# Kernel tuning notes

Measured on AMD Instinct MI355X. Metric: run time of the kernel, lower is better.

The kernel has to match this reference:

```python
"""Hybrid chunk-causal encoder trunk: DEPTH layers, each with parallel head groups (Hymba-style).

Each layer:
  h = RMSNorm(x)
  one combined input projection h @ w_in -> columns partitioned into
    group A (chunked gMLP spatial gating, 4 groups x 128 ch): u, v
    group B (differential attention, 4 heads): q (2 x 64 per head), k (2 x 64), v (128)
  A: u*(W_s RMSNorm(v) + b), W_s is 128x128 per group, block-lower-triangular at CHUNK granularity
  B: (softmax(q1 k1^T) - lambda softmax(q2 k2^T)) v, QK-norm, NoPE, chunk-causal mask, 128-query blocks
  per-group output RMSNorm, concat over groups, one output projection, residual add
  h = RMSNorm(x); gated MLP with causal depthwise conv (width 3) on the gate branch; residual add

Inputs: x (BATCH, SEQ, D_MODEL) float32 plus per-layer parameters stacked on a leading DEPTH axis.
Output: (BATCH, SEQ, D_MODEL).
"""
import math
import jax, jax.numpy as jnp
from jax import lax

D_MODEL = 1024
BATCH = 16
SEQ = 2048
DEPTH = 4

CHUNK = 64
MIX_WIDTH = D_MODEL
A_WIDTH = MIX_WIDTH // 2
B_WIDTH = MIX_WIDTH - A_WIDTH
A_HEADS = 4
A_HEAD_DIM = A_WIDTH // A_HEADS
SPATIAL_CHUNK = 128
DIFF_HEADS = 4
DIFF_HEAD_DIM = B_WIDTH // (2 * DIFF_HEADS)
Q_BLOCK = 128
D_FF = 2816
CONV_WIDTH = 3
EPS = 1e-6
IN_WIDTH = 2 * A_WIDTH + 3 * B_WIDTH


def rms_norm(x, w):
    xf = x.astype(jnp.float32)
    y = xf * lax.rsqrt(jnp.mean(xf * xf, axis=-1, keepdims=True) + EPS)
    return (y * w.astype(jnp.float32)).astype(x.dtype)


def chunk_causal_mask(q_pos, k_pos):
    return (k_pos[None, :] // CHUNK) <= (q_pos[:, None] // CHUNK)


def spatial_gating_unit(u, v, v_norm_w, w_s, b_s):
    bsz, seq, heads, dh = v.shape
    v = rms_norm(v, v_norm_w)
    n_chunks = seq // SPATIAL_CHUNK
    pos = jnp.arange(SPATIAL_CHUNK)
    mask = chunk_causal_mask(pos, pos)
    w = jnp.where(mask[None], w_s, jnp.zeros_like(w_s)).astype(v.dtype)
    vc = v.reshape(bsz, n_chunks, SPATIAL_CHUNK, heads, dh)
    mixed = jnp.einsum('hij,bnjhd->bnihd', w, vc) + b_s.T.astype(v.dtype)[None, None, :, :, None]
    return u * mixed.reshape(bsz, seq, heads, dh)


def diff_attention(q, k, v, lam):
    seq = q.shape[1]
    scale = DIFF_HEAD_DIM ** -0.5
    outs = []
    for qb in range(seq // Q_BLOCK):
        start, end = qb * Q_BLOCK, (qb + 1) * Q_BLOCK
        q_blk = q[:, start:end].astype(jnp.float32)
        k_blk = k[:, :end].astype(jnp.float32)
        s = jnp.einsum('bihcd,bjhcd->bhcij', q_blk, k_blk) * scale
        mask = chunk_causal_mask(jnp.arange(start, end), jnp.arange(end))
        s = jnp.where(mask, s, -jnp.inf)
        p = jax.nn.softmax(s, axis=-1)
        a = p[:, :, 0] - lam * p[:, :, 1]
        outs.append(jnp.einsum('bhij,bjhe->bihe', a, v[:, :end].astype(jnp.float32)))
    return jnp.concatenate(outs, axis=1).astype(v.dtype)


def causal_depthwise_conv(g, w, b):
    seq = g.shape[1]
    gp = jnp.pad(g, ((0, 0), (CONV_WIDTH - 1, 0), (0, 0)))
    out = b.astype(g.dtype)
    for tap in range(CONV_WIDTH):
        out = out + w[tap].astype(g.dtype) * gp[:, tap:tap + seq]
    return out


def hybrid_layer(x, layer_idx, norm_attn_w, w_in, gmlp_v_norm_w, spatial_w, spatial_b,
                 gmlp_out_norm_w, q_norm_w, k_norm_w, lambda_q1, lambda_k1, lambda_q2,
                 lambda_k2, diff_out_norm_w, w_out, norm_ffn_w, w_gate, w_up, conv_w,
                 conv_b, w_down):
    bsz, seq, _ = x.shape
    h = rms_norm(x, norm_attn_w)
    proj = h @ w_in
    splits = [A_WIDTH, 2 * A_WIDTH, 2 * A_WIDTH + B_WIDTH, 2 * A_WIDTH + 2 * B_WIDTH]
    a_u, a_v, b_q, b_k, b_v = jnp.split(proj, splits, axis=-1)

    a_u = jax.nn.gelu(a_u, approximate=False).reshape(bsz, seq, A_HEADS, A_HEAD_DIM)
    a_v = jax.nn.gelu(a_v, approximate=False).reshape(bsz, seq, A_HEADS, A_HEAD_DIM)
    a_out = spatial_gating_unit(a_u, a_v, gmlp_v_norm_w, spatial_w, spatial_b)
    a_out = rms_norm(a_out, gmlp_out_norm_w).reshape(bsz, seq, A_WIDTH)

    q = rms_norm(b_q.reshape(bsz, seq, DIFF_HEADS, 2, DIFF_HEAD_DIM), q_norm_w)
    k = rms_norm(b_k.reshape(bsz, seq, DIFF_HEADS, 2, DIFF_HEAD_DIM), k_norm_w)
    v = b_v.reshape(bsz, seq, DIFF_HEADS, 2 * DIFF_HEAD_DIM)
    lambda_init = 0.8 - 0.6 * math.exp(-0.3 * (layer_idx + 1))
    lam = (jnp.exp(jnp.sum(lambda_q1.astype(jnp.float32) * lambda_k1.astype(jnp.float32)))
           - jnp.exp(jnp.sum(lambda_q2.astype(jnp.float32) * lambda_k2.astype(jnp.float32)))
           + lambda_init)
    o = diff_attention(q, k, v, lam)
    b_out = (rms_norm(o, diff_out_norm_w) * (1.0 - lambda_init)).reshape(bsz, seq, B_WIDTH)

    x = x + jnp.concatenate([a_out, b_out], axis=-1) @ w_out

    h = rms_norm(x, norm_ffn_w)
    g = causal_depthwise_conv(h @ w_gate, conv_w, conv_b)
    f = jax.nn.silu(g) * (h @ w_up)
    return x + f @ w_down


def setup_inputs(seed: int = 0) -> dict:
    key = jax.random.key(seed)
    ks = jax.random.split(key, 20)
    f32 = jnp.float32
    L = DEPTH
    res_scale = (2 * DEPTH) ** -0.5

    def nrm(k, shape, scale):
        return jax.random.normal(k, shape, f32) * scale

    return {
        "x": nrm(ks[0], (BATCH, SEQ, D_MODEL), 1.0),
        "norm_attn_w": 1.0 + nrm(ks[1], (L, D_MODEL), 0.02),
        "w_in": nrm(ks[2], (L, D_MODEL, IN_WIDTH), D_MODEL ** -0.5),
        "gmlp_v_norm_w": 1.0 + nrm(ks[3], (L, A_HEADS, A_HEAD_DIM), 0.02),
        "spatial_w": nrm(ks[4], (L, A_HEADS, SPATIAL_CHUNK, SPATIAL_CHUNK), SPATIAL_CHUNK ** -0.5),
        "spatial_b": 1.0 + nrm(ks[5], (L, A_HEADS, SPATIAL_CHUNK), 0.02),
        "gmlp_out_norm_w": 1.0 + nrm(ks[6], (L, A_HEADS, A_HEAD_DIM), 0.02),
        "q_norm_w": 1.0 + nrm(ks[7], (L, DIFF_HEAD_DIM), 0.02),
        "k_norm_w": 1.0 + nrm(ks[8], (L, DIFF_HEAD_DIM), 0.02),
        "lambda_q1": nrm(ks[9], (L, DIFF_HEAD_DIM), 0.1),
        "lambda_k1": nrm(ks[10], (L, DIFF_HEAD_DIM), 0.1),
        "lambda_q2": nrm(ks[11], (L, DIFF_HEAD_DIM), 0.1),
        "lambda_k2": nrm(ks[12], (L, DIFF_HEAD_DIM), 0.1),
        "diff_out_norm_w": 1.0 + nrm(ks[13], (L, 2 * DIFF_HEAD_DIM), 0.02),
        "w_out": nrm(ks[14], (L, MIX_WIDTH, D_MODEL), MIX_WIDTH ** -0.5 * res_scale),
        "norm_ffn_w": 1.0 + nrm(ks[15], (L, D_MODEL), 0.02),
        "w_gate": nrm(ks[16], (L, D_MODEL, D_FF), D_MODEL ** -0.5),
        "w_up": nrm(ks[17], (L, D_MODEL, D_FF), D_MODEL ** -0.5),
        "conv_w": nrm(ks[18], (L, CONV_WIDTH, D_FF), CONV_WIDTH ** -0.5),
        "conv_b": nrm(jax.random.fold_in(ks[18], 1), (L, D_FF), 0.02),
        "w_down": nrm(ks[19], (L, D_FF, D_MODEL), D_FF ** -0.5 * res_scale),
    }


def reference(x, norm_attn_w, w_in, gmlp_v_norm_w, spatial_w, spatial_b, gmlp_out_norm_w,
              q_norm_w, k_norm_w, lambda_q1, lambda_k1, lambda_q2, lambda_k2,
              diff_out_norm_w, w_out, norm_ffn_w, w_gate, w_up, conv_w, conv_b, w_down):
    for layer in range(DEPTH):
        x = hybrid_layer(
            x, layer, norm_attn_w[layer], w_in[layer], gmlp_v_norm_w[layer], spatial_w[layer],
            spatial_b[layer], gmlp_out_norm_w[layer], q_norm_w[layer], k_norm_w[layer],
            lambda_q1[layer], lambda_k1[layer], lambda_q2[layer], lambda_k2[layer],
            diff_out_norm_w[layer], w_out[layer], norm_ffn_w[layer], w_gate[layer], w_up[layer],
            conv_w[layer], conv_b[layer], w_down[layer])
    return x
```

## Files before the change

### kernel.hip

```cpp
#include <hip/hip_runtime.h>
#include <hip/hip_cooperative_groups.h>
#include <cstdio>
#include <cmath>
#include <cstring>

typedef unsigned short bf16_t;
#define DI __device__ __forceinline__

constexpr int T_TOK = 32768, DM = 1024, SEQ = 2048, DFF = 2816, INW = 2560, NLAYER = 4;
constexpr float EPS = 1e-6f;
constexpr float QSCALE = 0.125f * 1.4426950408889634f;

constexpr size_t MiB = 1024ull * 1024ull;
constexpr size_t OFF_XB = 0;
constexpr size_t OFF_R = 64 * MiB;
constexpr size_t OFF_U = OFF_R, OFF_Q = OFF_R + 32 * MiB, OFF_KB = OFF_R + 64 * MiB, OFF_GVT = OFF_R + 96 * MiB, OFF_VT = OFF_R + 128 * MiB, OFF_MIX = OFF_R + 160 * MiB;
constexpr size_t OFF_F = OFF_R, OFF_GB = OFF_R + 176 * MiB, OFF_PB = OFF_R + 188 * MiB, OFF_UB = OFF_R + 200 * MiB;
constexpr size_t OFF_W = 288 * MiB, W_STRIDE = 24 * MiB;
constexpr size_t WO_IN = 0, WO_OUT = 5 * MiB, WO_GU = 7 * MiB, WO_DN = 18 * MiB, WO_SP = 23 * MiB + 512 * 1024;
constexpr size_t OFF_SS1 = 384 * MiB, OFF_SS2 = OFF_SS1 + 256 * 1024, OFF_SSV = OFF_SS2 + 256 * 1024;
constexpr size_t OFF_BAR = 385 * MiB + 512 * 1024;
constexpr size_t OFF_TMP1 = 386 * MiB, OFF_TMP2 = 418 * MiB;

DI int tid_opaque() { int t = threadIdx.x; asm volatile("" : "+v"(t)); return t; }
// ... 86 lines not shown
            PG8_LDB(B0, 0, 0); PG8_SCHED; PG8_LDA(At, 0, 0); PG8_STAGE(PG8_SA(1, 1), a1 + hstep, voffA);
            PG8_WAIT_L(8); PG8_BAR; PG8_WAIT_L(0); PG8_MMA(0, 0, At, B0); PG8_BAR; PG8_SCHED;
            PG8_LDB(B1, 0, 1); PG8_STAGE(PG8_SB(0, 0), b2, voffB);
            PG8_BAR; PG8_WAIT_L(0); PG8_MMA(0, 1, At, B1); PG8_BAR;
            PG8_LDA(At, 0, 1); PG8_STAGE(PG8_SA(0, 0), a2, voffA);
            PG8_BAR; PG8_WAIT_L(0); PG8_MMA(1, 0, At, B0); PG8_BAR; PG8_SCHED;
            PG8_STAGE(PG8_SB(0, 1), b2 + hstep, voffB);
            PG8_WAIT_V(6); PG8_BAR; PG8_MMA(1, 1, At, B1); PG8_BAR;
            PG8_LDB(B0, 1, 0); PG8_SCHED; PG8_LDA(At, 1, 0); PG8_STAGE(PG8_SA(0, 1), a2 + hstep, voffA);
            PG8_WAIT_L(8); PG8_BAR; PG8_WAIT_L(0); PG8_MMA(0, 0, At, B0); PG8_BAR; PG8_SCHED;
            PG8_LDB(B1, 1, 1); PG8_STAGE(PG8_SB(1, 0), b3, voffB);
            PG8_BAR; PG8_WAIT_L(0); PG8_MMA(0, 1, At, B1); PG8_BAR;
            PG8_LDA(At, 1, 1); PG8_STAGE(PG8_SA(1, 0), a3, voffA);
            PG8_BAR; PG8_WAIT_L(0); PG8_MMA(1, 0, At, B0); PG8_BAR; PG8_SCHED;
            PG8_STAGE(PG8_SB(1, 1), b3 + hstep, voffB);
            PG8_WAIT_V(6); PG8_BAR; PG8_MMA(1, 1, At, B1); PG8_BAR;
        }
        if constexpr (!Epi::AFTER_DRAIN) { if (!Epi::TWICE || (ui & 1)) E(acc, cur, wr, wc, fr, fq); S.done(cur); }
        if (!has_next) break;
#pragma unroll
        for (int a = 0; a < 2; ++a)
#pragma unroll
            for (int b = 0; b < 2; ++b)
#pragma unroll
                for (int m = 0; m < 4; ++m)
#pragma unroll
                    for (int n = 0; n < 2; ++n) acc[a][b][m][n] = (f32x4){0.f, 0.f, 0.f, 0.f};
        cur = nxt; cA = nA; cB = nB; ++ui;
    }
    PG8_WAIT_V(0);
    if (wr == 0) PG8_BAR;
    PG8_BAR;
    if constexpr (Epi::AFTER_DRAIN) { E.fused(acc, cur, wr, wc, fr, fq, lds, wid, lane); S.done(cur); }
#undef PG8_SA
#undef PG8_SB
#undef PG8_STAGE
#undef PG8_LDA
#undef PG8_LDB
#undef PG8_MMA
#undef PG8_WAIT_V
#undef PG8_WAIT_L
#undef PG8_BAR
#undef PG8_SCHED
}
}

namespace cg = cooperative_groups;
using pg8::f32x4; using pg8::bf16x8; using pg8::Unit;
typedef unsigned u32x2_t __attribute__((ext_vector_type(2)));
typedef unsigned u32x4_t __attribute__((ext_vector_type(4)));
typedef float f32x16 __attribute__((ext_vector_type(16)));
typedef float f32x2_t __attribute__((ext_vector_type(2)));
#define LAS PG8_LAS
constexpr int LDS_BYTES = 131072 + 16;
#ifndef EN_MASK
#define EN_MASK 0x7f
#endif
#ifndef PROBE_EPI_ACE
#define PROBE_EPI_ACE 0
#endif
#ifndef PROBE_EPI_D
#define PROBE_EPI_D 0
#endif
#ifndef PROBE_SYNC
#define PROBE_SYNC 0
#endif
#ifndef PROBE_MASK
#define PROBE_MASK 0x00
#endif

DI unsigned pk2(float lo, float hi) { unsigned r; asm volatile("s_nop 0\n\tv_cvt_pk_bf16_f32 %0, %1, %2\n\ts_nop 1" : "=v"(r) : "v"(lo), "v"(hi)); return r; }
DI float bflo(unsigned w) { return __uint_as_float(w << 16); }
DI float bfhi(unsigned w) { return __uint_as_float(w & 0xffff0000u); }
DI float gelu1(float v) {
  const float av = fabsf(v), t = __builtin_amdgcn_rcpf(av * 0.2316418882f + 1.0f);
  float q = t * 0.5307027145f + (-0.7265760135f); q = q * t + 0.7107068705f; q = q * t + (-0.142248368f); q = q * t + 0.127414796f; q = q * t;
  const float e = __builtin_amdgcn_exp2f((v * v) * (-0.72134752044f));
  const float m = v * (q * e);
  return v < 0.f ? m : v - m;
}
DI float dpp_ror1(float v) { return __builtin_bit_cast(float, __builtin_amdgcn_update_dpp(0, __builtin_bit_cast(int, v), 0x121, 0xf, 0xf, false)); }
DI float dpp_ror2(float v) { return __builtin_bit_cast(float, __builtin_amdgcn_update_dpp(0, __builtin_bit_cast(int, v), 0x122, 0xf, 0xf, false)); }
typedef unsigned long long u64;
DI float fx2f(u64 v) { return (float)v * (1.0f / 1048576.0f); }
DI u64 f2fx(float v) { return (u64)(v * 1048576.0f + 0.5f); }
DI void fx_add(u64* p, float v) { __hip_atomic_fetch_add(p, f2fx(v), __ATOMIC_RELAXED, __HIP_MEMORY_SCOPE_AGENT); }
DI float rs1024(u64 ss) { return rsqrtf(fx2f(ss) * (1.0f / 1024.0f) + EPS); }

struct MParams { const float* in[21]; float* out; unsigned char* ws; int ph_lo, ph_hi; };
struct LP {
  const float *norm_attn_w, *w_in, *v_norm_w, *sp_w, *sp_b, *out_norm_w, *q_norm_w, *k_norm_w, *lq1, *lk1, *lq2, *lk2, *diff_norm_w, *w_out, *norm_ffn_w, *w_gate, *w_up, *conv_w, *conv_b, *w_down;
  float lambda_init;
  const bf16_t *WinT, *WoutT, *WguT, *WdT, *Wsp;
};
DI LP make_lp(const MParams& p, int l) {
  LP L;
  L.norm_attn_w = p.in[1] + (size_t)l * DM; L.w_in = p.in[2] + (size_t)l * DM * INW; L.v_norm_w = p.in[3] + (size_t)l * 512; L.sp_w = p.in[4] + (size_t)l * 65536; L.sp_b = p.in[5] + (size_t)l * 512;
  L.out_norm_w = p.in[6] + (size_t)l * 512; L.q_norm_w = p.in[7] + (size_t)l * 64; L.k_norm_w = p.in[8] + (size_t)l * 64; L.lq1 = p.in[9] + (size_t)l * 64; L.lk1 = p.in[10] + (size_t)l * 64;
  L.lq2 = p.in[11] + (size_t)l * 64; L.lk2 = p.in[12] + (size_t)l * 64; L.diff_norm_w = p.in[13] + (size_t)l * 128; L.w_out = p.in[14] + (size_t)l * DM * DM; L.norm_ffn_w = p.in[15] + (size_t)l * DM;
  L.w_gate = p.in[16] + (size_t)l * DM * DFF; L.w_up = p.in[17] + (size_t)l * DM * DFF; L.conv_w = p.in[18] + (size_t)l * 3 * DFF; L.conv_b = p.in[19] + (size_t)l * DFF; L.w_down = p.in[20] + (size_t)l * DFF * DM;
  L.lambda_init = 0.8f - 0.6f * expf(-0.3f * (float)(l + 1));
  const unsigned char* wb = p.ws + OFF_W + (size_t)l * W_STRIDE;
  L.WinT = (const bf16_t*)(wb + WO_IN); L.WoutT = (const bf16_t*)(wb + WO_OUT); L.WguT = (const bf16_t*)(wb + WO_GU); L.WdT = (const bf16_t*)(wb + WO_DN); L.Wsp = (const bf16_t*)(wb + WO_SP);
  return L;
}
DI float lam_of(const LP& lp) {
  const int lane = threadIdx.x & 63;
// ... 183 lines not shown
    }
  }
};
struct EpiD {
  static constexpr bool PERM = false, AFTER_DRAIN = false, TWICE = (PROBE_EPI_D != 0);
  const u64* SS2; const float *cw, *cb; bf16_t* F; float *GB, *PB, *UB;
  DI void operator()(const f32x4 (&acc)[2][2][4][2], const Unit& u, int wr, int wc, int fr, int fq) const {
    const int cbase = u.pn * 128 + wc * 32 + 8 * fq;
    const int rb0 = u.pm * 256 + wr * 64;
    u64 rsv[8]; f32x4 w0[2], w1[2], w2[2], bb[2];
#pragma unroll
    for (int g = 0; g < 8; ++g) rsv[g] = SS2[rb0 + (g >> 2) * 128 + (g & 3) * 16 + fr];
#pragma unroll
    for (int n = 0; n < 2; ++n) { w0[n] = *(const f32x4*)(cw + cbase + 4 * n); w1[n] = *(const f32x4*)(cw + DFF + cbase + 4 * n); w2[n] = *(const f32x4*)(cw + 2 * DFF + cbase + 4 * n); bb[n] = *(const f32x4*)(cb + cbase + 4 * n); }
#pragma unroll
    for (int ai = 0; ai < 2; ++ai) {
      const int rb = rb0 + ai * 128, bd = rb >> 6;
      float rs[4];
#pragma unroll
      for (int m = 0; m < 4; ++m) rs[m] = rs1024(rsv[ai * 4 + m]);
      unsigned fo[4][4];
#pragma unroll
      for (int n = 0; n < 2; ++n) {
        const int cn = cbase + 4 * n;
        f32x4 pg, ug, gg; float fv[4][4];
#pragma unroll
        for (int e = 0; e < 4; ++e) {
          float G[4], r1[4], r2[4];
#pragma unroll
          for (int m = 0; m < 4; ++m) { G[m] = acc[ai][0][m][n][e] * rs[m]; r1[m] = dpp_ror1(G[m]); r2[m] = dpp_ror2(G[m]); }
#pragma unroll
          for (int m = 0; m < 4; ++m) {
            const float p1 = (fr >= 1) ? r1[m] : (m > 0 ? r1[m > 0 ? m - 1 : 0] : 0.f);
            const float p2 = (fr >= 2) ? r2[m] : (m > 0 ? r2[m > 0 ? m - 1 : 0] : 0.f);
            const float g = w2[n][e] * G[m] + w1[n][e] * p1 + w0[n][e] * p2 + bb[n][e];
            const float uv = acc[ai][1][m][n][e] * rs[m];
            if (m == 0) { pg[e] = g; ug[e] = uv; }
            if (m == 3) gg[e] = G[3];
            fv[m][e] = g * __builtin_amdgcn_rcpf(1.0f + __expf(-g)) * uv;
          }
        }
#pragma unroll
        for (int m = 0; m < 4; ++m) { fo[m][2 * n] = pk2(fv[m][0], fv[m][1]); fo[m][2 * n + 1] = pk2(fv[m][2], fv[m][3]); }
        if (fr < 2) { *(f32x4*)(PB + (size_t)(bd * 2 + fr) * DFF + cn) = pg; *(f32x4*)(UB + (size_t)(bd * 2 + fr) * DFF + cn) = ug; }
        if (fr >= 14) { *(f32x4*)(GB + (size_t)(bd * 2 + fr - 14) * DFF + cn) = gg; }
      }
#pragma unroll
      for (int m = 0; m < 4; ++m) {
        if (!(m == 0 && fr < 2)) { u32x4_t w; w.x = fo[m][0]; w.y = fo[m][1]; w.z = fo[m][2]; w.w = fo[m][3]; *(u32x4_t*)(F + (size_t)(rb + 16 * m + fr) * DFF + cbase) = w; }
      }
    }
  }
};
DI void fixup_phase(const LP& lp, unsigned char* ws) {
  const float *GB = (const float*)(ws + OFF_GB), *PB = (const float*)(ws + OFF_PB), *UB = (const float*)(ws + OFF_UB); bf16_t* F = (bf16_t*)(ws + OFF_F);
  const int gtid = blockIdx.x * 512 + tid_opaque(), gsz = gridDim.x * 512;
  for (int w = gtid; w < 512 * 2 * 704; w += gsz) {
    const int c = (w % 704) * 4, j = (w / 704) & 1, bd = w / 1408;
    f32x4 g = *(const f32x4*)(PB + (size_t)(bd * 2 + j) * DFF + c);
    if (bd & 31) { const f32x4 gm1 = *(const f32x4*)(GB + (size_t)((bd - 1) * 2 + 1) * DFF + c); const f32x4 w0 = *(const f32x4*)(lp.conv_w + c);
      if (j == 0) { const f32x4 gm2 = *(const f32x4*)(GB + (size_t)((bd - 1) * 2) * DFF + c); const f32x4 w1 = *(const f32x4*)(lp.conv_w + DFF + c); g += w1 * gm1 + w0 * gm2; }
      else g += w0 * gm1; }
    const f32x4 uv = *(const f32x4*)(UB + (size_t)(bd * 2 + j) * DFF + c); float f[4];
#pragma unroll
    for (int e = 0; e < 4; ++e) f[e] = g[e] * __builtin_amdgcn_rcpf(1.0f + __expf(-g[e])) * uv[e];
    u32x2_t o; o.x = pk2(f[0], f[1]); o.y = pk2(f[2], f[3]);
    *(u32x2_t*)(F + (size_t)(bd * 64 + j) * DFF + c) = o;
  }
}

DI void spatial_phase(const LP& lp, unsigned char* ws, LAS unsigned char* lds) {
  const bf16_t *U = (const bf16_t*)(ws + OFF_U), *GVT = (const bf16_t*)(ws + OFF_GVT); const u64* SSV = (const u64*)(ws + OFF_SSV); bf16_t* MIX = (bf16_t*)(ws + OFF_MIX);
  LAS float* sr = (LAS float*)lds;
  const int tid = tid_opaque(), lane = tid & 63, w = __builtin_amdgcn_readfirstlane(tid >> 6), l15 = lane & 15, kq = lane >> 4;
  for (int it = blockIdx.x; it < 1024; it += gridDim.x) {
    const int h = it & 3, tok0 = (it >> 2) * 128;
    if (tid < 128) sr[tid] = rsqrtf(fx2f(SSV[(size_t)(tok0 + tid) * 4 + h]) * (1.0f / 128.0f) + EPS);
    __syncthreads();
    const int i0 = 16 * w, nks = (w < 4) ? 2 : 4, irow = tok0 + i0 + l15;
    bf16x8 yf[4];
#pragma unroll
    for (int ks = 0; ks < 4; ++ks) {
      u32x4_t o = (u32x4_t){0u, 0u, 0u, 0u};
      if (ks < nks) { const u32x4_t raw = *(const u32x4_t*)(lp.Wsp + (size_t)(h * 128 + i0 + l15) * 128 + ks * 32 + kq * 8);
        const LAS float* s = sr + ks * 32 + kq * 8;
        o.x = pk2(bflo(raw.x) * s[0], bfhi(raw.x) * s[1]); o.y = pk2(bflo(raw.y) * s[2], bfhi(raw.y) * s[3]); o.z = pk2(bflo(raw.z) * s[4], bfhi(raw.z) * s[5]); o.w = pk2(bflo(raw.w) * s[6], bfhi(raw.w) * s[7]); }
      yf[ks] = __builtin_bit_cast(bf16x8, o);
    }
    const float bias = lp.sp_b[h * 128 + i0 + l15];
    float o[8][4]; float ss = 0.f;
#pragma unroll
    for (int dt = 0; dt < 8; ++dt) {
      f32x4 acc = (f32x4){0.f, 0.f, 0.f, 0.f};
#pragma unroll
      for (int ks = 0; ks < 4; ++ks) if (ks < nks) {
        const bf16x8 xf = *(const bf16x8*)(GVT + (size_t)(h * 128 + 16 * dt + l15) * T_TOK + tok0 + ks * 32 + kq * 8);
        acc = __builtin_amdgcn_mfma_f32_16x16x32_bf16(xf, yf[ks], acc, 0, 0, 0); }
      const int d0 = 16 * dt + 4 * kq; const f32x4 wv = *(const f32x4*)(lp.v_norm_w + h * 128 + d0);
      const u32x2_t ur = *(const u32x2_t*)(U + (size_t)irow * 512 + h * 128 + d0);
      o[dt][0] = bflo(ur.x) * (acc[0] * wv[0] + bias); o[dt][1] = bfhi(ur.x) * (acc[1] * wv[1] + bias); o[dt][2] = bflo(ur.y) * (acc[2] * wv[2] + bias); o[dt][3] = bfhi(ur.y) * (acc[3] * wv[3] + bias);
      ss += (o[dt][0] * o[dt][0] + o[dt][1] * o[dt][1]) + (o[dt][2] * o[dt][2] + o[dt][3] * o[dt][3]);
    }
    ss += __shfl_xor(ss, 16); ss += __shfl_xor(ss, 32);
    const float rs = rsqrtf(ss * (1.0f / 128.0f) + EPS);
#pragma unroll
    for (int dt = 0; dt < 8; ++dt) { const int d0 = 16 * dt + 4 * kq; const f32x4 wo = *(const f32x4*)(lp.out_norm_w + h * 128 + d0);
      u32x2_t q; q.x = pk2(o[dt][0] * rs * wo[0], o[dt][1] * rs * wo[1]); q.y = pk2(o[dt][2] * rs * wo[2], o[dt][3] * rs * wo[3]);
      *(u32x2_t*)(MIX + (size_t)irow * 1024 + h * 128 + d0) = q; }
    __syncthreads();
  }
}

DI void attn_phase(const MParams& p, int l, LAS unsigned char* lds) {
  unsigned char* ws = p.ws;
  const bf16_t *Q = (const bf16_t*)(ws + OFF_Q), *KB = (const bf16_t*)(ws + OFF_KB), *VT = (const bf16_t*)(ws + OFF_VT); bf16_t* MIX = (bf16_t*)(ws + OFF_MIX);
  constexpr int KBUF = 16384, VBUF = 16384, STG = KBUF + VBUF, QOFF = 2 * STG;
  static_assert(QOFF + 65536 <= LDS_BYTES, "attention LDS");
  const float lambda_init = 0.8f - 0.6f * expf(-0.3f * (float)(l + 1));
  const float* dnw = p.in[13] + l * 128;
#pragma unroll 1
  for (int pi = blockIdx.x; pi < 256; pi += gridDim.x) {
    const int b = pi >> 4, h = (pi >> 2) & 3, j = pi & 3;
#pragma unroll 1
    for (int it = 0; it < 2; ++it) {
      const int tid = tid_opaque(), lane = tid & 63, w = __builtin_amdgcn_readfirstlane(tid >> 6), l31 = lane & 31, hh = lane >> 5;
      const int qb = it ? j : 7 - j, t0 = b * 2048 + 256 * qb, ntl = 4 * qb + 4, ntw = 4 * qb + (w >> 1) + 1;
#pragma unroll
      for (int i = 0; i < 8; ++i) { const int P = (w * 8 + i) * 64 + lane, row = P >> 4, pos = P & 15, pc = pos ^ (row & 15);
        __builtin_amdgcn_global_load_lds((const unsigned*)(Q + (size_t)(t0 + row) * 512 + h * 128 + pc * 8), (LAS unsigned*)(lds + QOFF + (w * 8 + i) * 1024), 16, 0, 0); }
      const bf16_t* kbase = KB + (size_t)(b * 2048) * 512 + h * 128; const bf16_t* vbase = VT + (size_t)(h * 128) * T_TOK + b * 2048;
      int koff[2], voff[2];
#pragma unroll
      for (int i = 0; i < 2; ++i) { const int P = (w * 2 + i) * 64 + lane; { const int row = P >> 4, pos = P & 15, pc = pos ^ (row & 15); koff[i] = row * 512 + pc * 8; }
        { const int row = P >> 3, pos = P & 7, pc = pos ^ ((row >> 1) & 7); voff[i] = row * T_TOK + pc * 8; } }
#define ATT_STAGE(kt, buf) do { _Pragma("unroll") for (int i = 0; i < 2; ++i) { \
        __builtin_amdgcn_global_load_lds((const unsigned*)(kbase + (size_t)(kt) * (64 * 512) + koff[i]), (LAS unsigned*)(lds + (buf) * STG + (w * 2 + i) * 1024), 16, 0, 0); \
        __builtin_amdgcn_global_load_lds((const unsigned*)(vbase + (kt) * 64 + voff[i]), (LAS unsigned*)(lds + (buf) * STG + KBUF + (w * 2 + i) * 1024), 16, 0, 0); } } while (0)
      ATT_STAGE(0, 0);
      asm volatile("s_waitcnt vmcnt(0)" ::: "memory");
      __syncthreads();
      f32x16 O[2][4];
#pragma unroll
      for (int c = 0; c < 2; ++c)
#pragma unroll
        for (int bk = 0; bk < 4; ++bk)
#pragma unroll
          for (int i = 0; i < 16; ++i) O[c][bk][i] = 0.f;
      float lsum[2] = {0.f, 0.f};
      const int qr = 32 * w + l31;
      int k_lane = l31 * 256 + ((hh ^ (l31 & 15)) << 4), q_lane = QOFF + qr * 256 + ((hh ^ (qr & 15)) << 4), v_lane = KBUF + l31 * 128 + ((hh ^ ((l31 >> 1) & 7)) << 4);
#pragma unroll 1
      for (int kt = 0; kt < ntl; ++kt) {
        if (kt + 1 < ntl) ATT_STAGE(kt + 1, (kt + 1) & 1);
        if (kt < ntw) {
          asm volatile("" : "+v"(k_lane), "+v"(q_lane), "+v"(v_lane));
          const LAS unsigned char* tb = lds + (kt & 1) * STG;
#pragma unroll
          for (int kb = 0; kb < 2; ++kb) {
            bf16x8 pf[2][2];
#pragma unroll
            for (int c = 0; c < 2; ++c) {
              f32x16 S;
#pragma unroll
              for (int i = 0; i < 16; ++i) S[i] = 0.f;
#pragma unroll
              for (int ks = 0; ks < 4; ++ks) {
                const int xo = (c * 8 + ks * 2) << 4;
                const bf16x8 qf = *(const LAS bf16x8*)(lds + (q_lane ^ xo));
                const bf16x8 kf = *(const LAS bf16x8*)(tb + (k_lane ^ xo) + kb * 8192);
                S = __builtin_amdgcn_mfma_f32_32x32x16_bf16(kf, qf, S, 0, 0, 0);
              }
              float ls = 0.f;
#pragma unroll
              for (int hs = 0; hs < 2; ++hs) { u32x4_t pw;
#pragma unroll
                for (int t = 0; t < 4; ++t) { const float a = __builtin_amdgcn_exp2f(S[8 * hs + 2 * t]), bq = __builtin_amdgcn_exp2f(S[8 * hs + 2 * t + 1]); ls += a + bq; pw[t] = pk2(a, bq); }
                pf[c][hs] = __builtin_bit_cast(bf16x8, pw); }
              lsum[c] += ls;
              __builtin_amdgcn_sched_barrier(0);
            }
#pragma unroll
            for (int bk = 0; bk < 4; ++bk) {
              const bf16x8 v0 = *(const LAS bf16x8*)(tb + (v_lane ^ ((2 * kb) << 5)) + bk * 4096);
              const bf16x8 v1 = *(const LAS bf16x8*)(tb + (v_lane ^ ((2 * kb + 1) << 5)) + bk * 4096);
              O[0][bk] = __builtin_amdgcn_mfma_f32_32x32x16_bf16(v0, pf[0][0], O[0][bk], 0, 0, 0);
              O[1][bk] = __builtin_amdgcn_mfma_f32_32x32x16_bf16(v0, pf[1][0], O[1][bk], 0, 0, 0);
              O[0][bk] = __builtin_amdgcn_mfma_f32_32x32x16_bf16(v1, pf[0][1], O[0][bk], 0, 0, 0);
              O[1][bk] = __builtin_amdgcn_mfma_f32_32x32x16_bf16(v1, pf[1][1], O[1][bk], 0, 0, 0);
              __builtin_amdgcn_sched_barrier(0);
            }
          }
        }
        asm volatile("s_waitcnt vmcnt(0)" ::: "memory");
        __syncthreads();
      }
#undef ATT_STAGE
      const int tid2 = tid_opaque(), lane2 = tid2 & 63, w2 = __builtin_amdgcn_readfirstlane(tid2 >> 6), hh2 = lane2 >> 5, qr2 = 32 * w2 + (lane2 & 31);
      float lam;
      { const float* q1 = p.in[9] + l * 64; const float* k1 = p.in[10] + l * 64; const float* q2 = p.in[11] + l * 64; const float* k2 = p.in[12] + l * 64;
        float a = q1[lane2] * k1[lane2], bq = q2[lane2] * k2[lane2]; a = wave_sum(a); bq = wave_sum(bq); lam = expf(a) - expf(bq) + lambda_init; }
      float l1 = lsum[0], l2 = lsum[1]; l1 += __shfl_xor(l1, 32); l2 += __shfl_xor(l2, 32);
      const float inv1 = 1.0f / l1, inv2 = lam / l2; float ss = 0.f;
#pragma unroll
      for (int bk = 0; bk < 4; ++bk)
#pragma unroll
        for (int i = 0; i < 16; ++i) { const float o = O[0][bk][i] * inv1 - O[1][bk][i] * inv2; O[0][bk][i] = o; ss += o * o; }
      ss += __shfl_xor(ss, 32);
      const float rs = rsqrtf(ss * (1.0f / 128.0f) + EPS) * (1.0f - lambda_init);
      bf16_t* orow = MIX + (size_t)(t0 + qr2) * 1024 + 512 + h * 128;
#pragma unroll
      for (int bk = 0; bk < 4; ++bk)
#pragma unroll
        for (int g = 0; g < 4; ++g) { const int dv0 = 32 * bk + 8 * g + 4 * hh2; const f32x4 wv = *(const f32x4*)(dnw + dv0);
          u32x2_t q; q.x = pk2(O[0][bk][4 * g] * rs * wv[0], O[0][bk][4 * g + 1] * rs * wv[1]); q.y = pk2(O[0][bk][4 * g + 2] * rs * wv[2], O[0][bk][4 * g + 3] * rs * wv[3]);
          *(u32x2_t*)(orow + dv0) = q; }
    }
  }
}


#define XB_TMO      128
#define XB_XCNT(j)  (256  + 64 * (j))
#define XB_XSUB(j)  (1280 + 64 * (j))
#define XB_XGEN(j)  (2304 + 64 * (j))
#define XB_TOP      3328
#define XB_TOPGEN   3392
#define XCD_BAR_WORDS 3456
#define XB_SPIN_CAP (1u << 18)

__device__ __forceinline__ unsigned xb_ld(unsigned* p)              { return __hip_atomic_load(p, __ATOMIC_RELAXED, __HIP_MEMORY_SCOPE_AGENT); }
__device__ __forceinline__ unsigned xb_add(unsigned* p, unsigned v) { return __hip_atomic_fetch_add(p, v, __ATOMIC_RELAXED, __HIP_MEMORY_SCOPE_AGENT); }
__device__ __forceinline__ unsigned xb_xcc_id() { return (unsigned)__builtin_amdgcn_s_getreg((3 << 11) | 20) & 0xFu; }
#define XB_SPIN(cond, bar) do { unsigned _sp = 0; while (cond) { __builtin_amdgcn_s_sleep(1); \
    if ((++_sp & 255u) == 0u) { if (xb_ld(&(bar)[XB_TMO])) break; if (_sp > XB_SPIN_CAP) { atomicAdd(&(bar)[XB_TMO], 1u); break; } } } } while (0)

struct XcdBarrier {
    unsigned* bar; unsigned x;
    volatile LAS unsigned* st;
};

__device__ __forceinline__ XcdBarrier xcd_barrier_post(unsigned* bar, volatile LAS unsigned* st) {
    XcdBarrier b; b.bar = bar; b.x = xb_xcc_id(); b.st = st;
    if (threadIdx.x == 0) (void)xb_add(&bar[XB_XCNT(b.x)], 1u);
    return b;
}
__device__ __forceinline__ void xcd_barrier_complete(unsigned* bar, unsigned x, unsigned& nloc, unsigned& nx) {
    const unsigned G = gridDim.x * gridDim.y * gridDim.z;
    unsigned sum, cnt, mine, sp = 0u;
    for (;;) {
        sum = 0u; cnt = 0u; mine = 0u;
#pragma unroll
        for (unsigned j = 0; j < 16; ++j) { const unsigned c = xb_ld(&bar[XB_XCNT(j)]); sum += c; cnt += (c > 0u) ? 1u : 0u; mine = (j == x) ? c : mine; }
        if (sum == G) break;
        __builtin_amdgcn_s_sleep(1);
        if ((++sp & 255u) == 0u) { if (xb_ld(&bar[XB_TMO])) break; if (sp > XB_SPIN_CAP) { atomicAdd(&bar[XB_TMO], 1u); break; } }
    }
    nloc = mine > 0u ? mine : 1u; nx = cnt > 0u ? cnt : 1u;
}

__device__ __forceinline__ void xcd_barrier(const XcdBarrier& b) {
    asm volatile("s_waitcnt vmcnt(0)" ::: "memory");
    __syncthreads();
    if (threadIdx.x == 0) {
        unsigned* bar = b.bar;
        __builtin_amdgcn_s_waitcnt(0);
        unsigned nloc = b.st[0], nx = b.st[1];
        if (nloc == 0u) { xcd_barrier_complete(bar, b.x, nloc, nx); b.st[0] = nloc; b.st[1] = nx; }
        const unsigned old = xb_add(&bar[XB_XSUB(b.x)], 1u);
        const unsigned gen = old / nloc;
        if (old + 1u == (gen + 1u) * nloc) {
            __builtin_amdgcn_fence(__ATOMIC_RELEASE, "agent");
            asm volatile("s_waitcnt vmcnt(0)" ::: "memory");
            const unsigned og = xb_add(&bar[XB_TOP], 1u);
            const unsigned tg = og / nx;
            if (og + 1u == (tg + 1u) * nx) xb_add(&bar[XB_TOPGEN], 1u);
            else XB_SPIN(xb_ld(&bar[XB_TOPGEN]) == tg, bar);
            __builtin_amdgcn_fence(__ATOMIC_ACQUIRE, "agent");
            xb_add(&bar[XB_XGEN(b.x)], 1u);
            asm volatile("s_waitcnt vmcnt(0)" ::: "memory");
        } else {
            XB_SPIN(xb_ld(&bar[XB_XGEN(b.x)]) == gen, bar);
            __builtin_amdgcn_fence(__ATOMIC_ACQUIRE, "agent");
            asm volatile("s_waitcnt vmcnt(0)" ::: "memory");
        }
    }
    __syncthreads();
}

DI void zero_u64(u64* p, int n) { for (int i = blockIdx.x * 512 + tid_opaque(); i < n; i += gridDim.x * 512) p[i] = 0ull; }

#if PROBE_EPI_ACE
typedef DupOrder OrderACE;
#else
typedef pg8::StaticOrder OrderACE;
#endif
DI void phaseA(const MParams& p, int l, LAS unsigned char* lds) {
  unsigned char* ws = p.ws; const bf16_t* XB = (const bf16_t*)(ws + OFF_XB); const bf16_t* WinT = (const bf16_t*)(ws + OFF_W + (size_t)l * W_STRIDE + WO_IN); const u64* SS1 = (const u64*)(ws + OFF_SS1);
  zero_u64((u64*)(ws + OFF_SS2), T_TOK);
  { pg8::Gemm g{XB, WinT, T_TOK, 1536, DM}; OrderACE S; S.init(T_TOK, 1536, gridDim.x, blockIdx.x);
    EpiA1 E{SS1, (bf16_t*)(ws + OFF_U), (bf16_t*)(ws + OFF_Q), (bf16_t*)(ws + OFF_KB), p.in[7] + l * 64, p.in[8] + l * 64}; pg8::gemm_phase<EpiA1, OrderACE>(lds, g, S, E); }
  { pg8::Gemm g{WinT + (size_t)1536 * DM, XB, 1024, T_TOK, DM}; OrderACE S; S.init(1024, T_TOK, gridDim.x, blockIdx.x);
    EpiA2 E{SS1, (bf16_t*)(ws + OFF_GVT), (bf16_t*)(ws + OFF_VT), (u64*)(ws + OFF_SSV)}; pg8::gemm_phase<EpiA2, OrderACE>(lds, g, S, E); }
}
DI void phaseCE(const MParams& p, int l, bool isC, LAS unsigned char* lds) {
  unsigned char* ws = p.ws; const unsigned char* wb = ws + OFF_W + (size_t)l * W_STRIDE;
  if (isC) zero_u64((u64*)(ws + OFF_SS1), T_TOK);
  pg8::Gemm g{(const bf16_t*)(ws + (isC ? OFF_MIX : OFF_F)), (const bf16_t*)(wb + (isC ? WO_OUT : WO_DN)), T_TOK, DM, isC ? DM : DFF}; OrderACE S; S.init(T_TOK, DM, gridDim.x, blockIdx.x);
  EpiResid E{(isC && l == 0) ? p.in[0] : nullptr, (!isC && l == NLAYER - 1) ? p.out : nullptr, (bf16_t*)(ws + OFF_XB), (u64*)(ws + (isC ? OFF_SS2 : OFF_SS1))}; pg8::gemm_phase<EpiResid, OrderACE>(lds, g, S, E);
}
DI void phaseD(const MParams& p, int l, LAS unsigned char* lds) {
  unsigned char* ws = p.ws;
  zero_u64((u64*)(ws + OFF_SSV), T_TOK * 4);
  pg8::Gemm g{(const bf16_t*)(ws + OFF_XB), (const bf16_t*)(ws + OFF_W + (size_t)l * W_STRIDE + WO_GU), T_TOK, 2 * DFF, DM};
#if PROBE_EPI_D
  DupOrder S;
#else
  pg8::StaticOrder S;
#endif
  S.init(T_TOK, 2 * DFF, gridDim.x, blockIdx.x);
  EpiD E{(const u64*)(ws + OFF_SS2), p.in[18] + (size_t)l * 3 * DFF, p.in[19] + (size_t)l * DFF, (bf16_t*)(ws + OFF_F), (float*)(ws + OFF_GB), (float*)(ws + OFF_PB), (float*)(ws + OFF_UB)};
#if PROBE_EPI_D
  pg8::gemm_phase<EpiD, DupOrder>(lds, g, S, E);
#else
  pg8::gemm_phase<EpiD, pg8::StaticOrder>(lds, g, S, E);
#endif
}

__global__ void __launch_bounds__(512) k_run(MParams p) {
  extern __shared__ __attribute__((aligned(16))) unsigned char lds_raw[];
  LAS unsigned char* lds = (LAS unsigned char*)lds_raw;
  cg::grid_group grid = cg::this_grid();
  if (threadIdx.x < 4) ((LAS unsigned*)(lds + 131072))[threadIdx.x] = 0u;
  __syncthreads();
  XcdBarrier xbar = xcd_barrier_post((unsigned*)(p.ws + OFF_BAR), (volatile LAS unsigned*)(lds + 131072));
  if (p.ph_lo < 0) grid.sync();
  for (int ph = p.ph_lo; ph < p.ph_hi; ++ph) {
    for (int rep = 0; rep < 1 + ((PROBE_MASK >> (ph == 0 ? 6 : (ph - 1) % 6)) & 1); ++rep) {
    if (ph == 0) { if (EN_MASK & 1) prologue(p); }
    else {
      const int l = (ph - 1) / 6, s = (ph - 1) % 6;
      if (s == 0) { if (EN_MASK & 2) phaseA(p, l, lds); }
      else if (s == 1) { if (EN_MASK & 4) attn_phase(p, l, lds); if (EN_MASK & 8) { const LP lp = make_lp(p, l); spatial_phase(lp, p.ws, lds); } }
      else if (s == 2 || s == 5) { if (EN_MASK & 16) phaseCE(p, l, s == 2, lds); }
      else if (s == 3) { if (EN_MASK & 32) phaseD(p, l, lds); }
      else { if (EN_MASK & 64) { const LP lp = make_lp(p, l); fixup_phase(lp, p.ws); } }
    }
    }
    if (ph + 1 < p.ph_hi) xcd_barrier(xbar);
  }
}

extern "C" void kernel_launch(void* const* d_in, const int* in_sizes, int n_in, void* d_out, int out_size, void* d_ws, size_t ws_size, hipStream_t stream) {
  static int grid_blocks = 0;
  if (!grid_blocks) {
    (void)hipFuncSetAttribute((const void*)k_run, hipFuncAttributeMaxDynamicSharedMemorySize, LDS_BYTES);
    int dev = 0, cus = 0, per_cu = 0; (void)hipGetDevice(&dev); (void)hipDeviceGetAttribute(&cus, hipDeviceAttributeMultiprocessorCount, dev);
    (void)hipOccupancyMaxActiveBlocksPerMultiprocessor(&per_cu, (const void*)k_run, 512, LDS_BYTES); if (per_cu < 1) per_cu = 1;
    grid_blocks = cus * per_cu; if (grid_blocks > 256) grid_blocks = 256;
  }
  MParams mp; memset(&mp, 0, sizeof(mp));
  for (int i = 0; i < 21; ++i) mp.in[i] = (const float*)d_in[i];
  mp.out = (float*)d_out; mp.ws = (unsigned char*)d_ws; mp.ph_lo = 0; mp.ph_hi = 1 + 6 * NLAYER;
  (void)hipMemsetAsync((unsigned char*)d_ws + OFF_BAR, 0, 3456 * sizeof(unsigned), stream);
  void* args[] = {&mp};
  hipError_t e = hipLaunchCooperativeKernel((const void*)k_run, dim3(grid_blocks), dim3(512), args, LDS_BYTES, stream);
  if (e != hipSuccess) fprintf(stderr, "cooperative launch failed: %s (grid %d)\n", hipGetErrorString(e), grid_blocks);
}
```

Measured before the change: 4.642 ms.

## Fold conv fixup into down-projection GEMM phase, dropping one grid barrier per layer

The separate fixup phase, which patches the chunk-boundary rows of the causal depthwise conv and gated activation, is removed. Each block now runs the fixup for the row panels it will consume in the down-projection GEMM, right before that GEMM. This removes one grid-wide barrier per layer and localizes the fixup work. It relies on each block's GEMM schedule mapping panel rows exactly to the rows it fixed up, and it also strips the probe and enable-mask scaffolding from the phase loop.

```diff
diff --git a/kernel.hip b/kernel.hip
--- a/kernel.hip
+++ b/kernel.hip
@@ -452,20 +452,25 @@
     }
   }
 };
-DI void fixup_phase(const LP& lp, unsigned char* ws) {
+DI void fixup_panel(const float* conv_w, unsigned char* ws, int pm, int tid) {
   const float *GB = (const float*)(ws + OFF_GB), *PB = (const float*)(ws + OFF_PB), *UB = (const float*)(ws + OFF_UB); bf16_t* F = (bf16_t*)(ws + OFF_F);
-  const int gtid = blockIdx.x * 512 + tid_opaque(), gsz = gridDim.x * 512;
-  for (int w = gtid; w < 512 * 2 * 704; w += gsz) {
-    const int c = (w % 704) * 4, j = (w / 704) & 1, bd = w / 1408;
-    f32x4 g = *(const f32x4*)(PB + (size_t)(bd * 2 + j) * DFF + c);
-    if (bd & 31) { const f32x4 gm1 = *(const f32x4*)(GB + (size_t)((bd - 1) * 2 + 1) * DFF + c); const f32x4 w0 = *(const f32x4*)(lp.conv_w + c);
-      if (j == 0) { const f32x4 gm2 = *(const f32x4*)(GB + (size_t)((bd - 1) * 2) * DFF + c); const f32x4 w1 = *(const f32x4*)(lp.conv_w + DFF + c); g += w1 * gm1 + w0 * gm2; }
-      else g += w0 * gm1; }
-    const f32x4 uv = *(const f32x4*)(UB + (size_t)(bd * 2 + j) * DFF + c); float f[4];
-#pragma unroll
-    for (int e = 0; e < 4; ++e) f[e] = g[e] * __builtin_amdgcn_rcpf(1.0f + __expf(-g[e])) * uv[e];
-    u32x2_t o; o.x = pk2(f[0], f[1]); o.y = pk2(f[2], f[3]);
-    *(u32x2_t*)(F + (size_t)(bd * 64 + j) * DFF + c) = o;
+#pragma unroll 1
+  for (int k0 = 0; k0 < 11; k0 += 4) {
+    f32x4 g[4], gm1[4], gm2[4], uv[4], w0[4], w1[4]; int cc[4], jj[4], bb[4];
+#pragma unroll
+    for (int k = 0; k < 4; ++k) { const int w = tid + 512 * (k0 + k < 11 ? k0 + k : 10); const int c = (w % 704) * 4, j = (w / 704) & 1, bd = pm * 4 + w / 1408; cc[k] = c; jj[k] = j; bb[k] = bd;
+      const int bp = (bd & 31) ? bd - 1 : bd;
+      g[k] = *(const f32x4*)(PB + (size_t)(bd * 2 + j) * DFF + c); uv[k] = *(const f32x4*)(UB + (size_t)(bd * 2 + j) * DFF + c);
+      gm1[k] = *(const f32x4*)(GB + (size_t)(bp * 2 + 1) * DFF + c); gm2[k] = *(const f32x4*)(GB + (size_t)(bp * 2) * DFF + c);
+      w0[k] = *(const f32x4*)(conv_w + c); w1[k] = *(const f32x4*)(conv_w + DFF + c); }
+#pragma unroll
+    for (int k = 0; k < 4; ++k) if (k0 + k < 11) { f32x4 gg = g[k];
+      if (bb[k] & 31) { if (jj[k] == 0) gg += w1[k] * gm1[k] + w0[k] * gm2[k]; else gg += w0[k] * gm1[k]; }
+      float f[4];
+#pragma unroll
+      for (int e = 0; e < 4; ++e) f[e] = gg[e] * __builtin_amdgcn_rcpf(1.0f + __expf(-gg[e])) * uv[k][e];
+      u32x2_t o; o.x = pk2(f[0], f[1]); o.y = pk2(f[2], f[3]);
+      *(u32x2_t*)(F + (size_t)(bb[k] * 64 + jj[k]) * DFF + cc[k]) = o; }
   }
 }
 
@@ -706,6 +711,8 @@
   unsigned char* ws = p.ws; const unsigned char* wb = ws + OFF_W + (size_t)l * W_STRIDE;
   if (isC) zero_u64((u64*)(ws + OFF_SS1), T_TOK);
   pg8::Gemm g{(const bf16_t*)(ws + (isC ? OFF_MIX : OFF_F)), (const bf16_t*)(wb + (isC ? WO_OUT : WO_DN)), T_TOK, DM, isC ? DM : DFF}; OrderACE S; S.init(T_TOK, DM, gridDim.x, blockIdx.x);
+  if (!isC) { const int tid = tid_opaque(); Unit uu; for (int i = 0; S.next(i, uu); ++i) fixup_panel(p.in[18] + (size_t)l * 3 * DFF, ws, uu.pm, tid);
+    asm volatile("s_waitcnt vmcnt(0)" ::: "memory"); __syncthreads(); }
   EpiResid E{(isC && l == 0) ? p.in[0] : nullptr, (!isC && l == NLAYER - 1) ? p.out : nullptr, (bf16_t*)(ws + OFF_XB), (u64*)(ws + (isC ? OFF_SS2 : OFF_SS1))}; pg8::gemm_phase<EpiResid, OrderACE>(lds, g, S, E);
 }
 DI void phaseD(const MParams& p, int l, LAS unsigned char* lds) {
@@ -735,16 +742,13 @@
   XcdBarrier xbar = xcd_barrier_post((unsigned*)(p.ws + OFF_BAR), (volatile LAS unsigned*)(lds + 131072));
   if (p.ph_lo < 0) grid.sync();
   for (int ph = p.ph_lo; ph < p.ph_hi; ++ph) {
-    for (int rep = 0; rep < 1 + ((PROBE_MASK >> (ph == 0 ? 6 : (ph - 1) % 6)) & 1); ++rep) {
-    if (ph == 0) { if (EN_MASK & 1) prologue(p); }
+    if (ph == 0) prologue(p);
     else {
-      const int l = (ph - 1) / 6, s = (ph - 1) % 6;
-      if (s == 0) { if (EN_MASK & 2) phaseA(p, l, lds); }
-      else if (s == 1) { if (EN_MASK & 4) attn_phase(p, l, lds); if (EN_MASK & 8) { const LP lp = make_lp(p, l); spatial_phase(lp, p.ws, lds); } }
-      else if (s == 2 || s == 5) { if (EN_MASK & 16) phaseCE(p, l, s == 2, lds); }
-      else if (s == 3) { if (EN_MASK & 32) phaseD(p, l, lds); }
-      else { if (EN_MASK & 64) { const LP lp = make_lp(p, l); fixup_phase(lp, p.ws); } }
-    }
+      const int l = (ph - 1) / 5, s = (ph - 1) % 5;
+      if (s == 0) phaseA(p, l, lds);
+      else if (s == 1) { attn_phase(p, l, lds); const LP lp = make_lp(p, l); spatial_phase(lp, p.ws, lds); }
+      else if (s == 2 || s == 4) phaseCE(p, l, s == 2, lds);
+      else phaseD(p, l, lds);
     }
     if (ph + 1 < p.ph_hi) xcd_barrier(xbar);
   }
@@ -760,7 +764,7 @@
   }
   MParams mp; memset(&mp, 0, sizeof(mp));
   for (int i = 0; i < 21; ++i) mp.in[i] = (const float*)d_in[i];
-  mp.out = (float*)d_out; mp.ws = (unsigned char*)d_ws; mp.ph_lo = 0; mp.ph_hi = 1 + 6 * NLAYER;
+  mp.out = (float*)d_out; mp.ws = (unsigned char*)d_ws; mp.ph_lo = 0; mp.ph_hi = 1 + 5 * NLAYER;
   (void)hipMemsetAsync((unsigned char*)d_ws + OFF_BAR, 0, 3456 * sizeof(unsigned), stream);
   void* args[] = {&mp};
   hipError_t e = hipLaunchCooperativeKernel((const void*)k_run, dim3(grid_blocks), dim3(512), args, LDS_BYTES, stream);
```

New measurement: 4.681 ms. Within noise of the previous version (+0.9%).

## Stage spatial-gating operands through LDS and triple-buffer attention K/V loads

Applied to the files above, without the earlier changes.

The spatial gating phase now prefetches the next item's GVT tile into a double-buffered LDS region with async global-to-LDS loads. It also prefetches that item's weights, U and SSV into registers and caches the norm weights and bias in LDS. The attention phase moves from double to triple buffering, so K/V tiles are issued two iterations ahead with partial vmcnt waits. LDS grows to 160 KiB, and a few words at offset 131072 that attention now overlaps are saved and restored. This raises LDS and register pressure and may reduce occupancy.

```diff
diff --git a/kernel.hip b/kernel.hip
--- a/kernel.hip
+++ b/kernel.hip
@@ -162,7 +162,7 @@
 typedef float f32x16 __attribute__((ext_vector_type(16)));
 typedef float f32x2_t __attribute__((ext_vector_type(2)));
 #define LAS PG8_LAS
-constexpr int LDS_BYTES = 131072 + 16;
+constexpr int LDS_BYTES = 163840;
 #ifndef EN_MASK
 #define EN_MASK 0x7f
 #endif
@@ -471,51 +471,76 @@
 
 DI void spatial_phase(const LP& lp, unsigned char* ws, LAS unsigned char* lds) {
   const bf16_t *U = (const bf16_t*)(ws + OFF_U), *GVT = (const bf16_t*)(ws + OFF_GVT); const u64* SSV = (const u64*)(ws + OFF_SSV); bf16_t* MIX = (bf16_t*)(ws + OFF_MIX);
-  LAS float* sr = (LAS float*)lds;
+  constexpr int TB = 32768;
+  LAS float* sr = (LAS float*)(lds + 2 * TB);
   const int tid = tid_opaque(), lane = tid & 63, w = __builtin_amdgcn_readfirstlane(tid >> 6), l15 = lane & 15, kq = lane >> 4;
-  for (int it = blockIdx.x; it < 1024; it += gridDim.x) {
-    const int h = it & 3, tok0 = (it >> 2) * 128;
-    if (tid < 128) sr[tid] = rsqrtf(fx2f(SSV[(size_t)(tok0 + tid) * 4 + h]) * (1.0f / 128.0f) + EPS);
+#define SP_STAGE(item, buf) do { const int h_ = (item) & 3, t_ = ((item) >> 2) * 128; _Pragma("unroll") for (int i = 0; i < 4; ++i) { const int P = (w * 4 + i) * 64 + lane, row = P >> 4, pc = (P & 15) ^ (row & 15); \
+    __builtin_amdgcn_global_load_lds((const unsigned*)(GVT + (size_t)(h_ * 128 + row) * T_TOK + t_ + pc * 8), (LAS unsigned*)(lds + (buf) * TB + (w * 4 + i) * 1024), 16, 0, 0); } } while (0)
+  LAS float* vn_l = sr + 128; LAS float* on_l = vn_l + 512; LAS float* sb_l = on_l + 512;
+  int it = blockIdx.x, buf = 0;
+  if (it < 1024) SP_STAGE(it, 0);
+  { const float a = lp.v_norm_w[tid], b = lp.out_norm_w[tid], c = lp.sp_b[tid]; vn_l[tid] = a; on_l[tid] = b; sb_l[tid] = c; }
+  asm volatile("s_waitcnt vmcnt(0)" ::: "memory");
+  __syncthreads();
+  const int x_lane = l15 * 256 + ((kq ^ l15) << 4);
+  const int i0 = 16 * w, nks = (w < 4) ? 2 : 4;
+  u32x4_t rawN[4]; u32x2_t urN[8]; u64 ssvN = 0ull;
+#define SP_LOADREGS(item) do { const int h_ = (item) & 3, t_ = ((item) >> 2) * 128; \
+    _Pragma("unroll") for (int ks = 0; ks < 4; ++ks) rawN[ks] = (ks < nks) ? *(const u32x4_t*)(lp.Wsp + (size_t)(h_ * 128 + i0 + l15) * 128 + ks * 32 + kq * 8) : (u32x4_t){0u, 0u, 0u, 0u}; \
+    _Pragma("unroll") for (int dt = 0; dt < 8; ++dt) urN[dt] = *(const u32x2_t*)(U + (size_t)(t_ + i0 + l15) * 512 + h_ * 128 + 16 * dt + 4 * kq); \
+    ssvN = (tid < 128) ? SSV[(size_t)(t_ + tid) * 4 + h_] : 0ull; } while (0)
+  if (it < 1024) SP_LOADREGS(it);
+  for (; it < 1024; it += gridDim.x, buf ^= 1) {
+    const int h = it & 3, tok0 = (it >> 2) * 128, irow = tok0 + i0 + l15;
+    u32x4_t raw[4]; u32x2_t ur[8];
+#pragma unroll
+    for (int ks = 0; ks < 4; ++ks) raw[ks] = rawN[ks];
+#pragma unroll
+    for (int dt = 0; dt < 8; ++dt) ur[dt] = urN[dt];
+    const u64 ssv = ssvN;
+    const float bias = sb_l[h * 128 + i0 + l15];
+    const int nit = it + gridDim.x;
+    if (nit < 1024) { SP_STAGE(nit, buf ^ 1); SP_LOADREGS(nit); }
+    if (tid < 128) sr[tid] = rsqrtf(fx2f(ssv) * (1.0f / 128.0f) + EPS);
     __syncthreads();
-    const int i0 = 16 * w, nks = (w < 4) ? 2 : 4, irow = tok0 + i0 + l15;
     bf16x8 yf[4];
 #pragma unroll
-    for (int ks = 0; ks < 4; ++ks) {
-      u32x4_t o = (u32x4_t){0u, 0u, 0u, 0u};
-      if (ks < nks) { const u32x4_t raw = *(const u32x4_t*)(lp.Wsp + (size_t)(h * 128 + i0 + l15) * 128 + ks * 32 + kq * 8);
-        const LAS float* s = sr + ks * 32 + kq * 8;
-        o.x = pk2(bflo(raw.x) * s[0], bfhi(raw.x) * s[1]); o.y = pk2(bflo(raw.y) * s[2], bfhi(raw.y) * s[3]); o.z = pk2(bflo(raw.z) * s[4], bfhi(raw.z) * s[5]); o.w = pk2(bflo(raw.w) * s[6], bfhi(raw.w) * s[7]); }
-      yf[ks] = __builtin_bit_cast(bf16x8, o);
-    }
-    const float bias = lp.sp_b[h * 128 + i0 + l15];
+    for (int ks = 0; ks < 4; ++ks) { const LAS float* sp = sr + ks * 32 + kq * 8; const u32x4_t r = raw[ks]; u32x4_t o;
+      o.x = pk2(bflo(r.x) * sp[0], bfhi(r.x) * sp[1]); o.y = pk2(bflo(r.y) * sp[2], bfhi(r.y) * sp[3]); o.z = pk2(bflo(r.z) * sp[4], bfhi(r.z) * sp[5]); o.w = pk2(bflo(r.w) * sp[6], bfhi(r.w) * sp[7]);
+      yf[ks] = __builtin_bit_cast(bf16x8, o); }
+    const LAS unsigned char* tb = lds + buf * TB;
     float o[8][4]; float ss = 0.f;
 #pragma unroll
     for (int dt = 0; dt < 8; ++dt) {
       f32x4 acc = (f32x4){0.f, 0.f, 0.f, 0.f};
 #pragma unroll
       for (int ks = 0; ks < 4; ++ks) if (ks < nks) {
-        const bf16x8 xf = *(const bf16x8*)(GVT + (size_t)(h * 128 + 16 * dt + l15) * T_TOK + tok0 + ks * 32 + kq * 8);
+        const bf16x8 xf = *(const LAS bf16x8*)(tb + dt * 4096 + (x_lane ^ (ks << 6)));
         acc = __builtin_amdgcn_mfma_f32_16x16x32_bf16(xf, yf[ks], acc, 0, 0, 0); }
-      const int d0 = 16 * dt + 4 * kq; const f32x4 wv = *(const f32x4*)(lp.v_norm_w + h * 128 + d0);
-      const u32x2_t ur = *(const u32x2_t*)(U + (size_t)irow * 512 + h * 128 + d0);
-      o[dt][0] = bflo(ur.x) * (acc[0] * wv[0] + bias); o[dt][1] = bfhi(ur.x) * (acc[1] * wv[1] + bias); o[dt][2] = bflo(ur.y) * (acc[2] * wv[2] + bias); o[dt][3] = bfhi(ur.y) * (acc[3] * wv[3] + bias);
+      const int d0 = 16 * dt + 4 * kq; const f32x4 wv = *(const LAS f32x4*)(vn_l + h * 128 + d0);
+      o[dt][0] = bflo(ur[dt].x) * (acc[0] * wv[0] + bias); o[dt][1] = bfhi(ur[dt].x) * (acc[1] * wv[1] + bias); o[dt][2] = bflo(ur[dt].y) * (acc[2] * wv[2] + bias); o[dt][3] = bfhi(ur[dt].y) * (acc[3] * wv[3] + bias);
       ss += (o[dt][0] * o[dt][0] + o[dt][1] * o[dt][1]) + (o[dt][2] * o[dt][2] + o[dt][3] * o[dt][3]);
     }
     ss += __shfl_xor(ss, 16); ss += __shfl_xor(ss, 32);
     const float rs = rsqrtf(ss * (1.0f / 128.0f) + EPS);
 #pragma unroll
-    for (int dt = 0; dt < 8; ++dt) { const int d0 = 16 * dt + 4 * kq; const f32x4 wo = *(const f32x4*)(lp.out_norm_w + h * 128 + d0);
+    for (int dt = 0; dt < 8; ++dt) { const int d0 = 16 * dt + 4 * kq; const f32x4 wo = *(const LAS f32x4*)(on_l + h * 128 + d0);
       u32x2_t q; q.x = pk2(o[dt][0] * rs * wo[0], o[dt][1] * rs * wo[1]); q.y = pk2(o[dt][2] * rs * wo[2], o[dt][3] * rs * wo[3]);
       *(u32x2_t*)(MIX + (size_t)irow * 1024 + h * 128 + d0) = q; }
+    asm volatile("s_waitcnt vmcnt(8)" ::: "memory");
     __syncthreads();
   }
+#undef SP_STAGE
+#undef SP_LOADREGS
 }
 
 DI void attn_phase(const MParams& p, int l, LAS unsigned char* lds) {
   unsigned char* ws = p.ws;
   const bf16_t *Q = (const bf16_t*)(ws + OFF_Q), *KB = (const bf16_t*)(ws + OFF_KB), *VT = (const bf16_t*)(ws + OFF_VT); bf16_t* MIX = (bf16_t*)(ws + OFF_MIX);
-  constexpr int KBUF = 16384, VBUF = 16384, STG = KBUF + VBUF, QOFF = 2 * STG;
+  constexpr int KBUF = 16384, VBUF = 16384, STG = KBUF + VBUF, QOFF = 3 * STG;
   static_assert(QOFF + 65536 <= LDS_BYTES, "attention LDS");
+  const unsigned sv0 = __builtin_amdgcn_readfirstlane(((volatile LAS unsigned*)(lds + 131072))[0]), sv1 = __builtin_amdgcn_readfirstlane(((volatile LAS unsigned*)(lds + 131072))[1]), sv2 = __builtin_amdgcn_readfirstlane(((volatile LAS unsigned*)(lds + 131072))[2]);
+  __syncthreads();
   const float lambda_init = 0.8f - 0.6f * expf(-0.3f * (float)(l + 1));
   const float* dnw = p.in[13] + l * 128;
 #pragma unroll 1
@@ -536,9 +561,13 @@
 #define ATT_STAGE(kt, buf) do { _Pragma("unroll") for (int i = 0; i < 2; ++i) { \
         __builtin_amdgcn_global_load_lds((const unsigned*)(kbase + (size_t)(kt) * (64 * 512) + koff[i]), (LAS unsigned*)(lds + (buf) * STG + (w * 2 + i) * 1024), 16, 0, 0); \
         __builtin_amdgcn_global_load_lds((const unsigned*)(vbase + (kt) * 64 + voff[i]), (LAS unsigned*)(lds + (buf) * STG + KBUF + (w * 2 + i) * 1024), 16, 0, 0); } } while (0)
+#define ATT_STAGE_AT(kt, soff) do { _Pragma("unroll") for (int i = 0; i < 2; ++i) { \
+        __builtin_amdgcn_global_load_lds((const unsigned*)(kbase + (size_t)(kt) * (64 * 512) + koff[i]), (LAS unsigned*)(lds + (soff) + (w * 2 + i) * 1024), 16, 0, 0); \
+        __builtin_amdgcn_global_load_lds((const unsigned*)(vbase + (kt) * 64 + voff[i]), (LAS unsigned*)(lds + (soff) + KBUF + (w * 2 + i) * 1024), 16, 0, 0); } } while (0)
       ATT_STAGE(0, 0);
-      asm volatile("s_waitcnt vmcnt(0)" ::: "memory");
+      if (ntl > 1) { ATT_STAGE(1, 1); asm volatile("s_waitcnt vmcnt(4)" ::: "memory"); } else asm volatile("s_waitcnt vmcnt(0)" ::: "memory");
       __syncthreads();
+      int st_cur = 0, st_pre = 2 * STG;
       f32x16 O[2][4];
 #pragma unroll
       for (int c = 0; c < 2; ++c)
@@ -551,10 +580,10 @@
       int k_lane = l31 * 256 + ((hh ^ (l31 & 15)) << 4), q_lane = QOFF + qr * 256 + ((hh ^ (qr & 15)) << 4), v_lane = KBUF + l31 * 128 + ((hh ^ ((l31 >> 1) & 7)) << 4);
 #pragma unroll 1
       for (int kt = 0; kt < ntl; ++kt) {
-        if (kt + 1 < ntl) ATT_STAGE(kt + 1, (kt + 1) & 1);
+        if (kt + 2 < ntl) ATT_STAGE_AT(kt + 2, st_pre);
         if (kt < ntw) {
           asm volatile("" : "+v"(k_lane), "+v"(q_lane), "+v"(v_lane));
-          const LAS unsigned char* tb = lds + (kt & 1) * STG;
+          const LAS unsigned char* tb = lds + st_cur;
 #pragma unroll
           for (int kb = 0; kb < 2; ++kb) {
             bf16x8 pf[2][2];
@@ -591,10 +620,12 @@
             }
           }
         }
-        asm volatile("s_waitcnt vmcnt(0)" ::: "memory");
+        if (kt + 2 < ntl) asm volatile("s_waitcnt vmcnt(4)" ::: "memory"); else asm volatile("s_waitcnt vmcnt(0)" ::: "memory");
         __syncthreads();
+        st_pre = st_cur; st_cur = (st_cur == 2 * STG) ? 0 : st_cur + STG;
       }
 #undef ATT_STAGE
+#undef ATT_STAGE_AT
       const int tid2 = tid_opaque(), lane2 = tid2 & 63, w2 = __builtin_amdgcn_readfirstlane(tid2 >> 6), hh2 = lane2 >> 5, qr2 = 32 * w2 + (lane2 & 31);
       float lam;
       { const float* q1 = p.in[9] + l * 64; const float* k1 = p.in[10] + l * 64; const float* q2 = p.in[11] + l * 64; const float* k2 = p.in[12] + l * 64;
@@ -616,6 +647,9 @@
           *(u32x2_t*)(orow + dv0) = q; }
     }
   }
+  __syncthreads();
+  if (threadIdx.x == 0) { volatile LAS unsigned* stw = (volatile LAS unsigned*)(lds + 131072); stw[0] = sv0; stw[1] = sv1; stw[2] = sv2; }
+  __syncthreads();
 }
 
 
```

Measured after the change: 4.606 ms, median of 2. About the same (-0.8%).
